# Performance work log

Measured on AMD Instinct MI355X. Metric: run time of the kernel, lower is better.

Reference implementation:

```python
"""Hybrid chunk-causal encoder trunk: DEPTH layers, each with parallel head groups (Hymba-style).

Each layer:
  h = RMSNorm(x)
  one combined input projection h @ w_in -> columns partitioned into
    group A (chunked gMLP spatial gating, 4 groups x 128 ch): u, v
    group B (differential attention, 4 heads): q (2 x 64 per head), k (2 x 64), v (128)
  A: u*(W_s RMSNorm(v) + b), W_s is 128x128 per group, block-lower-triangular at CHUNK granularity
  B: (softmax(q1 k1^T) - lambda softmax(q2 k2^T)) v, QK-norm, NoPE, chunk-causal mask, 128-query blocks
  per-group output RMSNorm, concat over groups, one output projection, residual add
  h = RMSNorm(x); gated MLP with causal depthwise conv (width 3) on the gate branch; residual add

Inputs: x (BATCH, SEQ, D_MODEL) float32 plus per-layer parameters stacked on a leading DEPTH axis.
Output: (BATCH, SEQ, D_MODEL).
"""
import math
import jax, jax.numpy as jnp
from jax import lax

D_MODEL = 1024
BATCH = 16
SEQ = 2048
DEPTH = 4

CHUNK = 64
MIX_WIDTH = D_MODEL
A_WIDTH = MIX_WIDTH // 2
B_WIDTH = MIX_WIDTH - A_WIDTH
A_HEADS = 4
A_HEAD_DIM = A_WIDTH // A_HEADS
SPATIAL_CHUNK = 128
DIFF_HEADS = 4
DIFF_HEAD_DIM = B_WIDTH // (2 * DIFF_HEADS)
Q_BLOCK = 128
D_FF = 2816
CONV_WIDTH = 3
EPS = 1e-6
IN_WIDTH = 2 * A_WIDTH + 3 * B_WIDTH


def rms_norm(x, w):
    xf = x.astype(jnp.float32)
    y = xf * lax.rsqrt(jnp.mean(xf * xf, axis=-1, keepdims=True) + EPS)
    return (y * w.astype(jnp.float32)).astype(x.dtype)


def chunk_causal_mask(q_pos, k_pos):
    return (k_pos[None, :] // CHUNK) <= (q_pos[:, None] // CHUNK)


def spatial_gating_unit(u, v, v_norm_w, w_s, b_s):
    bsz, seq, heads, dh = v.shape
    v = rms_norm(v, v_norm_w)
    n_chunks = seq // SPATIAL_CHUNK
    pos = jnp.arange(SPATIAL_CHUNK)
    mask = chunk_causal_mask(pos, pos)
    w = jnp.where(mask[None], w_s, jnp.zeros_like(w_s)).astype(v.dtype)
    vc = v.reshape(bsz, n_chunks, SPATIAL_CHUNK, heads, dh)
    mixed = jnp.einsum('hij,bnjhd->bnihd', w, vc) + b_s.T.astype(v.dtype)[None, None, :, :, None]
    return u * mixed.reshape(bsz, seq, heads, dh)


def diff_attention(q, k, v, lam):
    seq = q.shape[1]
    scale = DIFF_HEAD_DIM ** -0.5
    outs = []
    for qb in range(seq // Q_BLOCK):
        start, end = qb * Q_BLOCK, (qb + 1) * Q_BLOCK
        q_blk = q[:, start:end].astype(jnp.float32)
        k_blk = k[:, :end].astype(jnp.float32)
        s = jnp.einsum('bihcd,bjhcd->bhcij', q_blk, k_blk) * scale
        mask = chunk_causal_mask(jnp.arange(start, end), jnp.arange(end))
        s = jnp.where(mask, s, -jnp.inf)
        p = jax.nn.softmax(s, axis=-1)
        a = p[:, :, 0] - lam * p[:, :, 1]
        outs.append(jnp.einsum('bhij,bjhe->bihe', a, v[:, :end].astype(jnp.float32)))
    return jnp.concatenate(outs, axis=1).astype(v.dtype)


def causal_depthwise_conv(g, w, b):
    seq = g.shape[1]
    gp = jnp.pad(g, ((0, 0), (CONV_WIDTH - 1, 0), (0, 0)))
    out = b.astype(g.dtype)
    for tap in range(CONV_WIDTH):
        out = out + w[tap].astype(g.dtype) * gp[:, tap:tap + seq]
    return out


def hybrid_layer(x, layer_idx, norm_attn_w, w_in, gmlp_v_norm_w, spatial_w, spatial_b,
                 gmlp_out_norm_w, q_norm_w, k_norm_w, lambda_q1, lambda_k1, lambda_q2,
                 lambda_k2, diff_out_norm_w, w_out, norm_ffn_w, w_gate, w_up, conv_w,
                 conv_b, w_down):
    bsz, seq, _ = x.shape
    h = rms_norm(x, norm_attn_w)
    proj = h @ w_in
    splits = [A_WIDTH, 2 * A_WIDTH, 2 * A_WIDTH + B_WIDTH, 2 * A_WIDTH + 2 * B_WIDTH]
    a_u, a_v, b_q, b_k, b_v = jnp.split(proj, splits, axis=-1)

    a_u = jax.nn.gelu(a_u, approximate=False).reshape(bsz, seq, A_HEADS, A_HEAD_DIM)
    a_v = jax.nn.gelu(a_v, approximate=False).reshape(bsz, seq, A_HEADS, A_HEAD_DIM)
    a_out = spatial_gating_unit(a_u, a_v, gmlp_v_norm_w, spatial_w, spatial_b)
    a_out = rms_norm(a_out, gmlp_out_norm_w).reshape(bsz, seq, A_WIDTH)

    q = rms_norm(b_q.reshape(bsz, seq, DIFF_HEADS, 2, DIFF_HEAD_DIM), q_norm_w)
    k = rms_norm(b_k.reshape(bsz, seq, DIFF_HEADS, 2, DIFF_HEAD_DIM), k_norm_w)
    v = b_v.reshape(bsz, seq, DIFF_HEADS, 2 * DIFF_HEAD_DIM)
    lambda_init = 0.8 - 0.6 * math.exp(-0.3 * (layer_idx + 1))
    lam = (jnp.exp(jnp.sum(lambda_q1.astype(jnp.float32) * lambda_k1.astype(jnp.float32)))
           - jnp.exp(jnp.sum(lambda_q2.astype(jnp.float32) * lambda_k2.astype(jnp.float32)))
           + lambda_init)
    o = diff_attention(q, k, v, lam)
    b_out = (rms_norm(o, diff_out_norm_w) * (1.0 - lambda_init)).reshape(bsz, seq, B_WIDTH)

    x = x + jnp.concatenate([a_out, b_out], axis=-1) @ w_out

    h = rms_norm(x, norm_ffn_w)
    g = causal_depthwise_conv(h @ w_gate, conv_w, conv_b)
    f = jax.nn.silu(g) * (h @ w_up)
    return x + f @ w_down


def setup_inputs(seed: int = 0) -> dict:
    key = jax.random.key(seed)
    ks = jax.random.split(key, 20)
    f32 = jnp.float32
    L = DEPTH
    res_scale = (2 * DEPTH) ** -0.5

    def nrm(k, shape, scale):
        return jax.random.normal(k, shape, f32) * scale

    return {
        "x": nrm(ks[0], (BATCH, SEQ, D_MODEL), 1.0),
        "norm_attn_w": 1.0 + nrm(ks[1], (L, D_MODEL), 0.02),
        "w_in": nrm(ks[2], (L, D_MODEL, IN_WIDTH), D_MODEL ** -0.5),
        "gmlp_v_norm_w": 1.0 + nrm(ks[3], (L, A_HEADS, A_HEAD_DIM), 0.02),
        "spatial_w": nrm(ks[4], (L, A_HEADS, SPATIAL_CHUNK, SPATIAL_CHUNK), SPATIAL_CHUNK ** -0.5),
        "spatial_b": 1.0 + nrm(ks[5], (L, A_HEADS, SPATIAL_CHUNK), 0.02),
        "gmlp_out_norm_w": 1.0 + nrm(ks[6], (L, A_HEADS, A_HEAD_DIM), 0.02),
        "q_norm_w": 1.0 + nrm(ks[7], (L, DIFF_HEAD_DIM), 0.02),
        "k_norm_w": 1.0 + nrm(ks[8], (L, DIFF_HEAD_DIM), 0.02),
        "lambda_q1": nrm(ks[9], (L, DIFF_HEAD_DIM), 0.1),
        "lambda_k1": nrm(ks[10], (L, DIFF_HEAD_DIM), 0.1),
        "lambda_q2": nrm(ks[11], (L, DIFF_HEAD_DIM), 0.1),
        "lambda_k2": nrm(ks[12], (L, DIFF_HEAD_DIM), 0.1),
        "diff_out_norm_w": 1.0 + nrm(ks[13], (L, 2 * DIFF_HEAD_DIM), 0.02),
        "w_out": nrm(ks[14], (L, MIX_WIDTH, D_MODEL), MIX_WIDTH ** -0.5 * res_scale),
        "norm_ffn_w": 1.0 + nrm(ks[15], (L, D_MODEL), 0.02),
        "w_gate": nrm(ks[16], (L, D_MODEL, D_FF), D_MODEL ** -0.5),
        "w_up": nrm(ks[17], (L, D_MODEL, D_FF), D_MODEL ** -0.5),
        "conv_w": nrm(ks[18], (L, CONV_WIDTH, D_FF), CONV_WIDTH ** -0.5),
        "conv_b": nrm(jax.random.fold_in(ks[18], 1), (L, D_FF), 0.02),
        "w_down": nrm(ks[19], (L, D_FF, D_MODEL), D_FF ** -0.5 * res_scale),
    }


def reference(x, norm_attn_w, w_in, gmlp_v_norm_w, spatial_w, spatial_b, gmlp_out_norm_w,
              q_norm_w, k_norm_w, lambda_q1, lambda_k1, lambda_q2, lambda_k2,
              diff_out_norm_w, w_out, norm_ffn_w, w_gate, w_up, conv_w, conv_b, w_down):
    for layer in range(DEPTH):
        x = hybrid_layer(
            x, layer, norm_attn_w[layer], w_in[layer], gmlp_v_norm_w[layer], spatial_w[layer],
            spatial_b[layer], gmlp_out_norm_w[layer], q_norm_w[layer], k_norm_w[layer],
            lambda_q1[layer], lambda_k1[layer], lambda_q2[layer], lambda_k2[layer],
            diff_out_norm_w[layer], w_out[layer], norm_ffn_w[layer], w_gate[layer], w_up[layer],
            conv_w[layer], conv_b[layer], w_down[layer])
    return x
```

## Files before the change

### kernel.hip

```cpp
#include <hip/hip_runtime.h>
#include <hip/hip_cooperative_groups.h>
#include <cstdio>
#include <cmath>
#include <cstring>

typedef unsigned short bf16_t;
#define DI __device__ __forceinline__

constexpr int T_TOK = 32768, DM = 1024, SEQ = 2048, DFF = 2816, INW = 2560, NLAYER = 4;
constexpr float EPS = 1e-6f;
constexpr float QSCALE = 0.125f * 1.4426950408889634f;

constexpr size_t MiB = 1024ull * 1024ull;
constexpr size_t OFF_XB = 0;
constexpr size_t OFF_R = 64 * MiB;
constexpr size_t OFF_U = OFF_R, OFF_Q = OFF_R + 32 * MiB, OFF_KB = OFF_R + 64 * MiB, OFF_GVT = OFF_R + 96 * MiB, OFF_VT = OFF_R + 128 * MiB, OFF_MIX = OFF_R + 160 * MiB;
constexpr size_t OFF_F = OFF_R, OFF_GB = OFF_R + 176 * MiB, OFF_PB = OFF_R + 188 * MiB, OFF_UB = OFF_R + 200 * MiB;
constexpr size_t OFF_W = 288 * MiB, W_STRIDE = 24 * MiB;
constexpr size_t WO_IN = 0, WO_OUT = 5 * MiB, WO_GU = 7 * MiB, WO_DN = 18 * MiB, WO_SP = 23 * MiB + 512 * 1024;
constexpr size_t OFF_SS1 = 384 * MiB, OFF_SS2 = OFF_SS1 + 256 * 1024, OFF_SSV = OFF_SS2 + 256 * 1024;
constexpr size_t OFF_BAR = 385 * MiB + 512 * 1024;
constexpr size_t OFF_TMP1 = 386 * MiB, OFF_TMP2 = 418 * MiB;

DI int tid_opaque() { int t = threadIdx.x; asm volatile("" : "+v"(t)); return t; }
// ... 291 lines not shown
          ss += ((v0[0] * v0[0] + v0[1] * v0[1]) + (v0[2] * v0[2] + v0[3] * v0[3])) + ((v1[0] * v1[0] + v1[1] * v1[1]) + (v1[2] * v1[2] + v1[3] * v1[3])); }
        ss += __shfl_xor(ss, 16); ss += __shfl_xor(ss, 32); if (fq == 0) fx_add(SS + row, ss);
        asm volatile("" ::: "memory"); }
    } else {
      u32x4_t nb[2];
#pragma unroll
      for (int bj = 0; bj < 2; ++bj) nb[bj] = *(const u32x4_t*)(XB + (size_t)row0 * DM + col0 + bj * 128);
#pragma unroll
      for (int g = 0; g < 8; ++g) { const int ai = g >> 2, m = g & 3; const int row = row0 + ai * 128 + m * 16; const size_t ro = (size_t)row * DM + col0; float ss = 0.f;
        u32x4_t cbv[2];
#pragma unroll
        for (int bj = 0; bj < 2; ++bj) cbv[bj] = nb[bj];
        if (g < 7) { const int r2 = row0 + ((g + 1) >> 2) * 128 + ((g + 1) & 3) * 16;
#pragma unroll
          for (int bj = 0; bj < 2; ++bj) nb[bj] = *(const u32x4_t*)(XB + (size_t)r2 * DM + col0 + bj * 128); }
#pragma unroll
        for (int bj = 0; bj < 2; ++bj) { const u32x4_t c = cbv[bj];
          const f32x4 v0 = acc[ai][bj][m][0] + (f32x4){bflo(c.x), bfhi(c.x), bflo(c.y), bfhi(c.y)}, v1 = acc[ai][bj][m][1] + (f32x4){bflo(c.z), bfhi(c.z), bflo(c.w), bfhi(c.w)};
          if (out32) { *(f32x4*)(out32 + ro + bj * 128) = v0; *(f32x4*)(out32 + ro + bj * 128 + 4) = v1; }
          else { u32x4_t w; w.x = pk2(v0[0], v0[1]); w.y = pk2(v0[2], v0[3]); w.z = pk2(v1[0], v1[1]); w.w = pk2(v1[2], v1[3]); *(u32x4_t*)(XB + ro + bj * 128) = w;
            ss += ((v0[0] * v0[0] + v0[1] * v0[1]) + (v0[2] * v0[2] + v0[3] * v0[3])) + ((v1[0] * v1[0] + v1[1] * v1[1]) + (v1[2] * v1[2] + v1[3] * v1[3])); } }
        if (!out32) { ss += __shfl_xor(ss, 16); ss += __shfl_xor(ss, 32); if (fq == 0) fx_add(SS + row, ss); }
        asm volatile("" ::: "memory"); }
    }
  }
};
struct EpiA1 {
  static constexpr bool PERM = false, AFTER_DRAIN = false, TWICE = (PROBE_EPI_ACE != 0);
  const u64* SS1; bf16_t *U, *Q, *KB; const float *qw, *kw;
  DI void operator()(const f32x4 (&acc)[2][2][4][2], const Unit& u, int wr, int wc, int fr, int fq) const {
    const int row0 = u.pm * 256 + wr * 64 + fr, lc0 = wc * 64 + 8 * fq, region = u.pn >> 1;
    u64 rsv[8];
#pragma unroll
    for (int g = 0; g < 8; ++g) rsv[g] = SS1[row0 + (g >> 2) * 128 + (g & 3) * 16];
    if (region == 0) {
#pragma unroll
      for (int g = 0; g < 8; ++g) { const int ai = g >> 2, m = g & 3; const int row = row0 + ai * 128 + m * 16; const float rs = rs1024(rsv[g]);
#pragma unroll
        for (int bj = 0; bj < 2; ++bj) { const f32x4 a = acc[ai][bj][m][0] * rs, b = acc[ai][bj][m][1] * rs; u32x4_t w;
          w.x = pk2(gelu1(a[0]), gelu1(a[1])); w.y = pk2(gelu1(a[2]), gelu1(a[3])); w.z = pk2(gelu1(b[0]), gelu1(b[1])); w.w = pk2(gelu1(b[2]), gelu1(b[3]));
          *(u32x4_t*)(U + (size_t)row * 512 + u.pn * 256 + lc0 + 32 * bj) = w; } }
    } else {
      const bool isq = region == 1; const float* wp = (isq ? qw : kw) + 8 * fq; bf16_t* dst = (isq ? Q : KB) + (u.pn & 1) * 256 + lc0; const float sc = isq ? QSCALE : 1.0f;
      f32x4 wv[2][2];
#pragma unroll
      for (int bj = 0; bj < 2; ++bj)
#pragma unroll
        for (int n = 0; n < 2; ++n) wv[bj][n] = *(const f32x4*)(wp + 32 * bj + 4 * n);
#pragma unroll
      for (int g = 0; g < 8; ++g) { const int ai = g >> 2, m = g & 3; const int row = row0 + ai * 128 + m * 16; const float rs = rs1024(rsv[g]); float ss = 0.f; f32x4 v[2][2];
#pragma unroll
        for (int bj = 0; bj < 2; ++bj)
#pragma unroll
          for (int n = 0; n < 2; ++n) { v[bj][n] = acc[ai][bj][m][n] * rs; const f32x4 t = v[bj][n]; ss += (t[0] * t[0] + t[1] * t[1]) + (t[2] * t[2] + t[3] * t[3]); }
        ss += __shfl_xor(ss, 16); ss += __shfl_xor(ss, 32);
        const float r2 = rsqrtf(ss * (1.0f / 64.0f) + EPS) * sc;
#pragma unroll
        for (int bj = 0; bj < 2; ++bj) { const f32x4 a = v[bj][0] * r2 * wv[bj][0], b = v[bj][1] * r2 * wv[bj][1]; u32x4_t w;
          w.x = pk2(a[0], a[1]); w.y = pk2(a[2], a[3]); w.z = pk2(b[0], b[1]); w.w = pk2(b[2], b[3]);
          *(u32x4_t*)(dst + (size_t)row * 512 + 32 * bj) = w; } }
    }
  }
};
struct EpiA2 {
  static constexpr bool PERM = false, AFTER_DRAIN = false, TWICE = (PROBE_EPI_ACE != 0);
  const u64* SS1; bf16_t *GVT, *VT; u64* SSV;
  DI void operator()(const f32x4 (&acc)[2][2][4][2], const Unit& u, int wr, int wc, int fr, int fq) const {
    const int colbase = u.pn * 256 + wc * 32;
    f32x4 rs[2][2];
#pragma unroll
    for (int bj = 0; bj < 2; ++bj)
#pragma unroll
      for (int n = 0; n < 2; ++n) { const u64* sp = SS1 + colbase + bj * 128 + n * 16 + 4 * fq; rs[bj][n] = (f32x4){rs1024(sp[0]), rs1024(sp[1]), rs1024(sp[2]), rs1024(sp[3])}; }
    if (u.pm < 2) {
#pragma unroll
      for (int ai = 0; ai < 2; ++ai) { const int head = 2 * u.pm + ai;
#pragma unroll
        for (int bj = 0; bj < 2; ++bj)
#pragma unroll
          for (int n = 0; n < 2; ++n) { f32x4 sq = (f32x4){0.f, 0.f, 0.f, 0.f}; const int tok = colbase + bj * 128 + n * 16 + 4 * fq;
#pragma unroll
            for (int m = 0; m < 4; ++m) { const int row = u.pm * 256 + ai * 128 + wr * 64 + m * 16 + fr;
              const f32x4 a = acc[ai][bj][m][n] * rs[bj][n]; f32x4 g; g[0] = gelu1(a[0]); g[1] = gelu1(a[1]); g[2] = gelu1(a[2]); g[3] = gelu1(a[3]);
              u32x2_t w; w.x = pk2(g[0], g[1]); w.y = pk2(g[2], g[3]); *(u32x2_t*)(GVT + (size_t)row * T_TOK + tok) = w; sq += g * g; }
#pragma unroll
            for (int e = 0; e < 4; ++e) sq[e] = row_sum16(sq[e]);
            if (fr == 0) {
#pragma unroll
              for (int e = 0; e < 4; ++e) fx_add(SSV + (size_t)(tok + e) * 4 + head, sq[e]); }
            asm volatile("" ::: "memory"); } }
    } else {
#pragma unroll
      for (int ai = 0; ai < 2; ++ai)
#pragma unroll
        for (int m = 0; m < 4; ++m) { const int row = (u.pm - 2) * 256 + ai * 128 + wr * 64 + m * 16 + fr;
#pragma unroll
          for (int bj = 0; bj < 2; ++bj)
#pragma unroll
            for (int n = 0; n < 2; ++n) { const f32x4 a = acc[ai][bj][m][n] * rs[bj][n]; u32x2_t w; w.x = pk2(a[0], a[1]); w.y = pk2(a[2], a[3]);
              *(u32x2_t*)(VT + (size_t)row * T_TOK + colbase + bj * 128 + n * 16 + 8 * (fq & 1) + 4 * (fq >> 1)) = w; } }
    }
  }
};
struct EpiD {
  static constexpr bool PERM = false, AFTER_DRAIN = false, TWICE = (PROBE_EPI_D != 0);
  const u64* SS2; const float *cw, *cb; bf16_t* F; float *GB, *PB, *UB;
  DI void operator()(const f32x4 (&acc)[2][2][4][2], const Unit& u, int wr, int wc, int fr, int fq) const {
    const int cbase = u.pn * 128 + wc * 32 + 8 * fq;
    const int rb0 = u.pm * 256 + wr * 64;
    u64 rsv[8]; f32x4 w0[2], w1[2], w2[2], bb[2];
#pragma unroll
    for (int g = 0; g < 8; ++g) rsv[g] = SS2[rb0 + (g >> 2) * 128 + (g & 3) * 16 + fr];
#pragma unroll
    for (int n = 0; n < 2; ++n) { w0[n] = *(const f32x4*)(cw + cbase + 4 * n); w1[n] = *(const f32x4*)(cw + DFF + cbase + 4 * n); w2[n] = *(const f32x4*)(cw + 2 * DFF + cbase + 4 * n); bb[n] = *(const f32x4*)(cb + cbase + 4 * n); }
#pragma unroll
    for (int ai = 0; ai < 2; ++ai) {
      const int rb = rb0 + ai * 128, bd = rb >> 6;
      float rs[4];
#pragma unroll
      for (int m = 0; m < 4; ++m) rs[m] = rs1024(rsv[ai * 4 + m]);
      unsigned fo[4][4];
#pragma unroll
      for (int n = 0; n < 2; ++n) {
        const int cn = cbase + 4 * n;
        f32x4 pg, ug, gg; float fv[4][4];
#pragma unroll
        for (int e = 0; e < 4; ++e) {
          float G[4], r1[4], r2[4];
#pragma unroll
          for (int m = 0; m < 4; ++m) { G[m] = acc[ai][0][m][n][e] * rs[m]; r1[m] = dpp_ror1(G[m]); r2[m] = dpp_ror2(G[m]); }
#pragma unroll
          for (int m = 0; m < 4; ++m) {
            const float p1 = (fr >= 1) ? r1[m] : (m > 0 ? r1[m > 0 ? m - 1 : 0] : 0.f);
            const float p2 = (fr >= 2) ? r2[m] : (m > 0 ? r2[m > 0 ? m - 1 : 0] : 0.f);
            const float g = w2[n][e] * G[m] + w1[n][e] * p1 + w0[n][e] * p2 + bb[n][e];
            const float uv = acc[ai][1][m][n][e] * rs[m];
            if (m == 0) { pg[e] = g; ug[e] = uv; }
            if (m == 3) gg[e] = G[3];
            fv[m][e] = g * __builtin_amdgcn_rcpf(1.0f + __expf(-g)) * uv;
          }
        }
#pragma unroll
        for (int m = 0; m < 4; ++m) { fo[m][2 * n] = pk2(fv[m][0], fv[m][1]); fo[m][2 * n + 1] = pk2(fv[m][2], fv[m][3]); }
        if (fr < 2) { *(f32x4*)(PB + (size_t)(bd * 2 + fr) * DFF + cn) = pg; *(f32x4*)(UB + (size_t)(bd * 2 + fr) * DFF + cn) = ug; }
        if (fr >= 14) { *(f32x4*)(GB + (size_t)(bd * 2 + fr - 14) * DFF + cn) = gg; }
      }
#pragma unroll
      for (int m = 0; m < 4; ++m) {
        if (!(m == 0 && fr < 2)) { u32x4_t w; w.x = fo[m][0]; w.y = fo[m][1]; w.z = fo[m][2]; w.w = fo[m][3]; *(u32x4_t*)(F + (size_t)(rb + 16 * m + fr) * DFF + cbase) = w; }
      }
    }
  }
};
DI void fixup_phase(const LP& lp, unsigned char* ws) {
  const float *GB = (const float*)(ws + OFF_GB), *PB = (const float*)(ws + OFF_PB), *UB = (const float*)(ws + OFF_UB); bf16_t* F = (bf16_t*)(ws + OFF_F);
  const int gtid = blockIdx.x * 512 + tid_opaque(), gsz = gridDim.x * 512;
  for (int w = gtid; w < 512 * 2 * 704; w += gsz) {
    const int c = (w % 704) * 4, j = (w / 704) & 1, bd = w / 1408;
    f32x4 g = *(const f32x4*)(PB + (size_t)(bd * 2 + j) * DFF + c);
    if (bd & 31) { const f32x4 gm1 = *(const f32x4*)(GB + (size_t)((bd - 1) * 2 + 1) * DFF + c); const f32x4 w0 = *(const f32x4*)(lp.conv_w + c);
      if (j == 0) { const f32x4 gm2 = *(const f32x4*)(GB + (size_t)((bd - 1) * 2) * DFF + c); const f32x4 w1 = *(const f32x4*)(lp.conv_w + DFF + c); g += w1 * gm1 + w0 * gm2; }
      else g += w0 * gm1; }
    const f32x4 uv = *(const f32x4*)(UB + (size_t)(bd * 2 + j) * DFF + c); float f[4];
#pragma unroll
    for (int e = 0; e < 4; ++e) f[e] = g[e] * __builtin_amdgcn_rcpf(1.0f + __expf(-g[e])) * uv[e];
    u32x2_t o; o.x = pk2(f[0], f[1]); o.y = pk2(f[2], f[3]);
    *(u32x2_t*)(F + (size_t)(bd * 64 + j) * DFF + c) = o;
  }
}

DI void spatial_phase(const LP& lp, unsigned char* ws, LAS unsigned char* lds) {
  const bf16_t *U = (const bf16_t*)(ws + OFF_U), *GVT = (const bf16_t*)(ws + OFF_GVT); const u64* SSV = (const u64*)(ws + OFF_SSV); bf16_t* MIX = (bf16_t*)(ws + OFF_MIX);
  constexpr int TB = 32768;
  LAS float* sr = (LAS float*)(lds + 2 * TB);
  const int tid = tid_opaque(), lane = tid & 63, w = __builtin_amdgcn_readfirstlane(tid >> 6), l15 = lane & 15, kq = lane >> 4;
#define SP_STAGE(item, buf) do { const int h_ = (item) & 3, t_ = ((item) >> 2) * 128; _Pragma("unroll") for (int i = 0; i < 4; ++i) { const int P = (w * 4 + i) * 64 + lane, row = P >> 4, pc = (P & 15) ^ (row & 15); \
    __builtin_amdgcn_global_load_lds((const unsigned*)(GVT + (size_t)(h_ * 128 + row) * T_TOK + t_ + pc * 8), (LAS unsigned*)(lds + (buf) * TB + (w * 4 + i) * 1024), 16, 0, 0); } } while (0)
  LAS float* vn_l = sr + 128; LAS float* on_l = vn_l + 512; LAS float* sb_l = on_l + 512;
  int it = blockIdx.x, buf = 0;
  if (it < 1024) SP_STAGE(it, 0);
  { const float a = lp.v_norm_w[tid], b = lp.out_norm_w[tid], c = lp.sp_b[tid]; vn_l[tid] = a; on_l[tid] = b; sb_l[tid] = c; }
  asm volatile("s_waitcnt vmcnt(0)" ::: "memory");
  __syncthreads();
  const int x_lane = l15 * 256 + ((kq ^ l15) << 4);
  const int i0 = 16 * w, nks = (w < 4) ? 2 : 4;
  u32x4_t rawN[4]; u32x2_t urN[8]; u64 ssvN = 0ull;
#define SP_LOADREGS(item) do { const int h_ = (item) & 3, t_ = ((item) >> 2) * 128; \
    _Pragma("unroll") for (int ks = 0; ks < 4; ++ks) rawN[ks] = (ks < nks) ? *(const u32x4_t*)(lp.Wsp + (size_t)(h_ * 128 + i0 + l15) * 128 + ks * 32 + kq * 8) : (u32x4_t){0u, 0u, 0u, 0u}; \
    _Pragma("unroll") for (int dt = 0; dt < 8; ++dt) urN[dt] = *(const u32x2_t*)(U + (size_t)(t_ + i0 + l15) * 512 + h_ * 128 + 16 * dt + 4 * kq); \
    ssvN = (tid < 128) ? SSV[(size_t)(t_ + tid) * 4 + h_] : 0ull; } while (0)
  if (it < 1024) SP_LOADREGS(it);
  for (; it < 1024; it += gridDim.x, buf ^= 1) {
    const int h = it & 3, tok0 = (it >> 2) * 128, irow = tok0 + i0 + l15;
    u32x4_t raw[4]; u32x2_t ur[8];
#pragma unroll
    for (int ks = 0; ks < 4; ++ks) raw[ks] = rawN[ks];
#pragma unroll
    for (int dt = 0; dt < 8; ++dt) ur[dt] = urN[dt];
    const u64 ssv = ssvN;
    const float bias = sb_l[h * 128 + i0 + l15];
    const int nit = it + gridDim.x;
    if (nit < 1024) { SP_STAGE(nit, buf ^ 1); SP_LOADREGS(nit); }
    if (tid < 128) sr[tid] = rsqrtf(fx2f(ssv) * (1.0f / 128.0f) + EPS);
    __syncthreads();
    bf16x8 yf[4];
#pragma unroll
    for (int ks = 0; ks < 4; ++ks) { const LAS float* sp = sr + ks * 32 + kq * 8; const u32x4_t r = raw[ks]; u32x4_t o;
      o.x = pk2(bflo(r.x) * sp[0], bfhi(r.x) * sp[1]); o.y = pk2(bflo(r.y) * sp[2], bfhi(r.y) * sp[3]); o.z = pk2(bflo(r.z) * sp[4], bfhi(r.z) * sp[5]); o.w = pk2(bflo(r.w) * sp[6], bfhi(r.w) * sp[7]);
      yf[ks] = __builtin_bit_cast(bf16x8, o); }
    const LAS unsigned char* tb = lds + buf * TB;
    float o[8][4]; float ss = 0.f;
#pragma unroll
    for (int dt = 0; dt < 8; ++dt) {
      f32x4 acc = (f32x4){0.f, 0.f, 0.f, 0.f};
#pragma unroll
      for (int ks = 0; ks < 4; ++ks) if (ks < nks) {
        const bf16x8 xf = *(const LAS bf16x8*)(tb + dt * 4096 + (x_lane ^ (ks << 6)));
        acc = __builtin_amdgcn_mfma_f32_16x16x32_bf16(xf, yf[ks], acc, 0, 0, 0); }
      const int d0 = 16 * dt + 4 * kq; const f32x4 wv = *(const LAS f32x4*)(vn_l + h * 128 + d0);
      o[dt][0] = bflo(ur[dt].x) * (acc[0] * wv[0] + bias); o[dt][1] = bfhi(ur[dt].x) * (acc[1] * wv[1] + bias); o[dt][2] = bflo(ur[dt].y) * (acc[2] * wv[2] + bias); o[dt][3] = bfhi(ur[dt].y) * (acc[3] * wv[3] + bias);
      ss += (o[dt][0] * o[dt][0] + o[dt][1] * o[dt][1]) + (o[dt][2] * o[dt][2] + o[dt][3] * o[dt][3]);
    }
    ss += __shfl_xor(ss, 16); ss += __shfl_xor(ss, 32);
    const float rs = rsqrtf(ss * (1.0f / 128.0f) + EPS);
#pragma unroll
    for (int dt = 0; dt < 8; ++dt) { const int d0 = 16 * dt + 4 * kq; const f32x4 wo = *(const LAS f32x4*)(on_l + h * 128 + d0);
      u32x2_t q; q.x = pk2(o[dt][0] * rs * wo[0], o[dt][1] * rs * wo[1]); q.y = pk2(o[dt][2] * rs * wo[2], o[dt][3] * rs * wo[3]);
      *(u32x2_t*)(MIX + (size_t)irow * 1024 + h * 128 + d0) = q; }
    asm volatile("s_waitcnt vmcnt(8)" ::: "memory");
    __syncthreads();
  }
#undef SP_STAGE
#undef SP_LOADREGS
}

DI void attn_phase(const MParams& p, int l, LAS unsigned char* lds) {
  unsigned char* ws = p.ws;
  const bf16_t *Q = (const bf16_t*)(ws + OFF_Q), *KB = (const bf16_t*)(ws + OFF_KB), *VT = (const bf16_t*)(ws + OFF_VT); bf16_t* MIX = (bf16_t*)(ws + OFF_MIX);
  constexpr int KBUF = 16384, VBUF = 16384, STG = KBUF + VBUF, QOFF = 3 * STG;
  static_assert(QOFF + 65536 <= LDS_BYTES, "attention LDS");
  const unsigned sv0 = __builtin_amdgcn_readfirstlane(((volatile LAS unsigned*)(lds + 131072))[0]), sv1 = __builtin_amdgcn_readfirstlane(((volatile LAS unsigned*)(lds + 131072))[1]), sv2 = __builtin_amdgcn_readfirstlane(((volatile LAS unsigned*)(lds + 131072))[2]);
  __syncthreads();
  const float lambda_init = 0.8f - 0.6f * expf(-0.3f * (float)(l + 1));
  const float* dnw = p.in[13] + l * 128;
#pragma unroll 1
  for (int pi = blockIdx.x; pi < 256; pi += gridDim.x) {
    const int b = pi >> 4, h = (pi >> 2) & 3, j = pi & 3;
#pragma unroll 1
    for (int it = 0; it < 2; ++it) {
      const int tid = tid_opaque(), lane = tid & 63, w = __builtin_amdgcn_readfirstlane(tid >> 6), l31 = lane & 31, hh = lane >> 5;
      const int qb = it ? j : 7 - j, t0 = b * 2048 + 256 * qb, ntl = 4 * qb + 4, ntw = 4 * qb + (w >> 1) + 1;
#pragma unroll
      for (int i = 0; i < 8; ++i) { const int P = (w * 8 + i) * 64 + lane, row = P >> 4, pos = P & 15, pc = pos ^ (row & 15);
        __builtin_amdgcn_global_load_lds((const unsigned*)(Q + (size_t)(t0 + row) * 512 + h * 128 + pc * 8), (LAS unsigned*)(lds + QOFF + (w * 8 + i) * 1024), 16, 0, 0); }
      const bf16_t* kbase = KB + (size_t)(b * 2048) * 512 + h * 128; const bf16_t* vbase = VT + (size_t)(h * 128) * T_TOK + b * 2048;
      int koff[2], voff[2];
#pragma unroll
      for (int i = 0; i < 2; ++i) { const int P = (w * 2 + i) * 64 + lane; { const int row = P >> 4, pos = P & 15, pc = pos ^ (row & 15); koff[i] = row * 512 + pc * 8; }
        { const int row = P >> 3, pos = P & 7, pc = pos ^ ((row >> 1) & 7); voff[i] = row * T_TOK + pc * 8; } }
#define ATT_STAGE(kt, buf) do { _Pragma("unroll") for (int i = 0; i < 2; ++i) { \
        __builtin_amdgcn_global_load_lds((const unsigned*)(kbase + (size_t)(kt) * (64 * 512) + koff[i]), (LAS unsigned*)(lds + (buf) * STG + (w * 2 + i) * 1024), 16, 0, 0); \
        __builtin_amdgcn_global_load_lds((const unsigned*)(vbase + (kt) * 64 + voff[i]), (LAS unsigned*)(lds + (buf) * STG + KBUF + (w * 2 + i) * 1024), 16, 0, 0); } } while (0)
#define ATT_STAGE_AT(kt, soff) do { _Pragma("unroll") for (int i = 0; i < 2; ++i) { \
        __builtin_amdgcn_global_load_lds((const unsigned*)(kbase + (size_t)(kt) * (64 * 512) + koff[i]), (LAS unsigned*)(lds + (soff) + (w * 2 + i) * 1024), 16, 0, 0); \
        __builtin_amdgcn_global_load_lds((const unsigned*)(vbase + (kt) * 64 + voff[i]), (LAS unsigned*)(lds + (soff) + KBUF + (w * 2 + i) * 1024), 16, 0, 0); } } while (0)
      ATT_STAGE(0, 0);
      if (ntl > 1) { ATT_STAGE(1, 1); asm volatile("s_waitcnt vmcnt(4)" ::: "memory"); } else asm volatile("s_waitcnt vmcnt(0)" ::: "memory");
      __syncthreads();
      int st_cur = 0, st_pre = 2 * STG;
      f32x16 O[2][4];
#pragma unroll
      for (int c = 0; c < 2; ++c)
#pragma unroll
        for (int bk = 0; bk < 4; ++bk)
#pragma unroll
          for (int i = 0; i < 16; ++i) O[c][bk][i] = 0.f;
      float lsum[2] = {0.f, 0.f};
      const int qr = 32 * w + l31;
      int k_lane = l31 * 256 + ((hh ^ (l31 & 15)) << 4), q_lane = QOFF + qr * 256 + ((hh ^ (qr & 15)) << 4), v_lane = KBUF + l31 * 128 + ((hh ^ ((l31 >> 1) & 7)) << 4);
#pragma unroll 1
      for (int kt = 0; kt < ntl; ++kt) {
        if (kt + 2 < ntl) ATT_STAGE_AT(kt + 2, st_pre);
        if (kt < ntw) {
          asm volatile("" : "+v"(k_lane), "+v"(q_lane), "+v"(v_lane));
          const LAS unsigned char* tb = lds + st_cur;
#pragma unroll
          for (int kb = 0; kb < 2; ++kb) {
            bf16x8 pf[2][2];
#pragma unroll
            for (int c = 0; c < 2; ++c) {
              f32x16 S;
#pragma unroll
              for (int i = 0; i < 16; ++i) S[i] = 0.f;
#pragma unroll
              for (int ks = 0; ks < 4; ++ks) {
                const int xo = (c * 8 + ks * 2) << 4;
                const bf16x8 qf = *(const LAS bf16x8*)(lds + (q_lane ^ xo));
                const bf16x8 kf = *(const LAS bf16x8*)(tb + (k_lane ^ xo) + kb * 8192);
                S = __builtin_amdgcn_mfma_f32_32x32x16_bf16(kf, qf, S, 0, 0, 0);
              }
              float ls = 0.f;
#pragma unroll
              for (int hs = 0; hs < 2; ++hs) { u32x4_t pw;
#pragma unroll
                for (int t = 0; t < 4; ++t) { const float a = __builtin_amdgcn_exp2f(S[8 * hs + 2 * t]), bq = __builtin_amdgcn_exp2f(S[8 * hs + 2 * t + 1]); ls += a + bq; pw[t] = pk2(a, bq); }
                pf[c][hs] = __builtin_bit_cast(bf16x8, pw); }
              lsum[c] += ls;
              __builtin_amdgcn_sched_barrier(0);
            }
#pragma unroll
            for (int bk = 0; bk < 4; ++bk) {
              const bf16x8 v0 = *(const LAS bf16x8*)(tb + (v_lane ^ ((2 * kb) << 5)) + bk * 4096);
              const bf16x8 v1 = *(const LAS bf16x8*)(tb + (v_lane ^ ((2 * kb + 1) << 5)) + bk * 4096);
              O[0][bk] = __builtin_amdgcn_mfma_f32_32x32x16_bf16(v0, pf[0][0], O[0][bk], 0, 0, 0);
              O[1][bk] = __builtin_amdgcn_mfma_f32_32x32x16_bf16(v0, pf[1][0], O[1][bk], 0, 0, 0);
              O[0][bk] = __builtin_amdgcn_mfma_f32_32x32x16_bf16(v1, pf[0][1], O[0][bk], 0, 0, 0);
              O[1][bk] = __builtin_amdgcn_mfma_f32_32x32x16_bf16(v1, pf[1][1], O[1][bk], 0, 0, 0);
              __builtin_amdgcn_sched_barrier(0);
            }
          }
        }
        if (kt + 2 < ntl) asm volatile("s_waitcnt vmcnt(4)" ::: "memory"); else asm volatile("s_waitcnt vmcnt(0)" ::: "memory");
        __syncthreads();
        st_pre = st_cur; st_cur = (st_cur == 2 * STG) ? 0 : st_cur + STG;
      }
#undef ATT_STAGE
#undef ATT_STAGE_AT
      const int tid2 = tid_opaque(), lane2 = tid2 & 63, w2 = __builtin_amdgcn_readfirstlane(tid2 >> 6), hh2 = lane2 >> 5, qr2 = 32 * w2 + (lane2 & 31);
      float lam;
      { const float* q1 = p.in[9] + l * 64; const float* k1 = p.in[10] + l * 64; const float* q2 = p.in[11] + l * 64; const float* k2 = p.in[12] + l * 64;
        float a = q1[lane2] * k1[lane2], bq = q2[lane2] * k2[lane2]; a = wave_sum(a); bq = wave_sum(bq); lam = expf(a) - expf(bq) + lambda_init; }
      float l1 = lsum[0], l2 = lsum[1]; l1 += __shfl_xor(l1, 32); l2 += __shfl_xor(l2, 32);
      const float inv1 = 1.0f / l1, inv2 = lam / l2; float ss = 0.f;
#pragma unroll
      for (int bk = 0; bk < 4; ++bk)
#pragma unroll
        for (int i = 0; i < 16; ++i) { const float o = O[0][bk][i] * inv1 - O[1][bk][i] * inv2; O[0][bk][i] = o; ss += o * o; }
      ss += __shfl_xor(ss, 32);
      const float rs = rsqrtf(ss * (1.0f / 128.0f) + EPS) * (1.0f - lambda_init);
      bf16_t* orow = MIX + (size_t)(t0 + qr2) * 1024 + 512 + h * 128;
#pragma unroll
      for (int bk = 0; bk < 4; ++bk)
#pragma unroll
        for (int g = 0; g < 4; ++g) { const int dv0 = 32 * bk + 8 * g + 4 * hh2; const f32x4 wv = *(const f32x4*)(dnw + dv0);
          u32x2_t q; q.x = pk2(O[0][bk][4 * g] * rs * wv[0], O[0][bk][4 * g + 1] * rs * wv[1]); q.y = pk2(O[0][bk][4 * g + 2] * rs * wv[2], O[0][bk][4 * g + 3] * rs * wv[3]);
          *(u32x2_t*)(orow + dv0) = q; }
    }
  }
  __syncthreads();
  if (threadIdx.x == 0) { volatile LAS unsigned* stw = (volatile LAS unsigned*)(lds + 131072); stw[0] = sv0; stw[1] = sv1; stw[2] = sv2; }
  __syncthreads();
}


#define XB_TMO      128
#define XB_XCNT(j)  (256  + 64 * (j))
#define XB_XSUB(j)  (1280 + 64 * (j))
#define XB_XGEN(j)  (2304 + 64 * (j))
#define XB_TOP      3328
#define XB_TOPGEN   3392
#define XCD_BAR_WORDS 3456
#define XB_SPIN_CAP (1u << 18)

__device__ __forceinline__ unsigned xb_ld(unsigned* p)              { return __hip_atomic_load(p, __ATOMIC_RELAXED, __HIP_MEMORY_SCOPE_AGENT); }
__device__ __forceinline__ unsigned xb_add(unsigned* p, unsigned v) { return __hip_atomic_fetch_add(p, v, __ATOMIC_RELAXED, __HIP_MEMORY_SCOPE_AGENT); }
__device__ __forceinline__ unsigned xb_xcc_id() { return (unsigned)__builtin_amdgcn_s_getreg((3 << 11) | 20) & 0xFu; }
#define XB_SPIN(cond, bar) do { unsigned _sp = 0; while (cond) { __builtin_amdgcn_s_sleep(1); \
    if ((++_sp & 255u) == 0u) { if (xb_ld(&(bar)[XB_TMO])) break; if (_sp > XB_SPIN_CAP) { atomicAdd(&(bar)[XB_TMO], 1u); break; } } } } while (0)

struct XcdBarrier {
    unsigned* bar; unsigned x;
    volatile LAS unsigned* st;
};

__device__ __forceinline__ XcdBarrier xcd_barrier_post(unsigned* bar, volatile LAS unsigned* st) {
    XcdBarrier b; b.bar = bar; b.x = xb_xcc_id(); b.st = st;
    if (threadIdx.x == 0) (void)xb_add(&bar[XB_XCNT(b.x)], 1u);
    return b;
}
__device__ __forceinline__ void xcd_barrier_complete(unsigned* bar, unsigned x, unsigned& nloc, unsigned& nx) {
    const unsigned G = gridDim.x * gridDim.y * gridDim.z;
    unsigned sum, cnt, mine, sp = 0u;
    for (;;) {
        sum = 0u; cnt = 0u; mine = 0u;
#pragma unroll
        for (unsigned j = 0; j < 16; ++j) { const unsigned c = xb_ld(&bar[XB_XCNT(j)]); sum += c; cnt += (c > 0u) ? 1u : 0u; mine = (j == x) ? c : mine; }
        if (sum == G) break;
        __builtin_amdgcn_s_sleep(1);
        if ((++sp & 255u) == 0u) { if (xb_ld(&bar[XB_TMO])) break; if (sp > XB_SPIN_CAP) { atomicAdd(&bar[XB_TMO], 1u); break; } }
    }
    nloc = mine > 0u ? mine : 1u; nx = cnt > 0u ? cnt : 1u;
}

__device__ __forceinline__ void xcd_barrier(const XcdBarrier& b) {
    asm volatile("s_waitcnt vmcnt(0)" ::: "memory");
    __syncthreads();
    if (threadIdx.x == 0) {
        unsigned* bar = b.bar;
        __builtin_amdgcn_s_waitcnt(0);
        unsigned nloc = b.st[0], nx = b.st[1];
        if (nloc == 0u) { xcd_barrier_complete(bar, b.x, nloc, nx); b.st[0] = nloc; b.st[1] = nx; }
        const unsigned old = xb_add(&bar[XB_XSUB(b.x)], 1u);
        const unsigned gen = old / nloc;
        if (old + 1u == (gen + 1u) * nloc) {
            __builtin_amdgcn_fence(__ATOMIC_RELEASE, "agent");
            asm volatile("s_waitcnt vmcnt(0)" ::: "memory");
            const unsigned og = xb_add(&bar[XB_TOP], 1u);
            const unsigned tg = og / nx;
            if (og + 1u == (tg + 1u) * nx) xb_add(&bar[XB_TOPGEN], 1u);
            else XB_SPIN(xb_ld(&bar[XB_TOPGEN]) == tg, bar);
            __builtin_amdgcn_fence(__ATOMIC_ACQUIRE, "agent");
            xb_add(&bar[XB_XGEN(b.x)], 1u);
            asm volatile("s_waitcnt vmcnt(0)" ::: "memory");
        } else {
            XB_SPIN(xb_ld(&bar[XB_XGEN(b.x)]) == gen, bar);
            __builtin_amdgcn_fence(__ATOMIC_ACQUIRE, "agent");
            asm volatile("s_waitcnt vmcnt(0)" ::: "memory");
        }
    }
    __syncthreads();
}

DI void zero_u64(u64* p, int n) { for (int i = blockIdx.x * 512 + tid_opaque(); i < n; i += gridDim.x * 512) p[i] = 0ull; }

#if PROBE_EPI_ACE
typedef DupOrder OrderACE;
#else
typedef pg8::StaticOrder OrderACE;
#endif
DI void phaseA(const MParams& p, int l, LAS unsigned char* lds) {
  unsigned char* ws = p.ws; const bf16_t* XB = (const bf16_t*)(ws + OFF_XB); const bf16_t* WinT = (const bf16_t*)(ws + OFF_W + (size_t)l * W_STRIDE + WO_IN); const u64* SS1 = (const u64*)(ws + OFF_SS1);
  zero_u64((u64*)(ws + OFF_SS2), T_TOK);
  { pg8::Gemm g{XB, WinT, T_TOK, 1536, DM}; OrderACE S; S.init(T_TOK, 1536, gridDim.x, blockIdx.x);
    EpiA1 E{SS1, (bf16_t*)(ws + OFF_U), (bf16_t*)(ws + OFF_Q), (bf16_t*)(ws + OFF_KB), p.in[7] + l * 64, p.in[8] + l * 64}; pg8::gemm_phase<EpiA1, OrderACE>(lds, g, S, E); }
  { pg8::Gemm g{WinT + (size_t)1536 * DM, XB, 1024, T_TOK, DM}; OrderACE S; S.init(1024, T_TOK, gridDim.x, blockIdx.x);
    EpiA2 E{SS1, (bf16_t*)(ws + OFF_GVT), (bf16_t*)(ws + OFF_VT), (u64*)(ws + OFF_SSV)}; pg8::gemm_phase<EpiA2, OrderACE>(lds, g, S, E); }
}
DI void phaseCE(const MParams& p, int l, bool isC, LAS unsigned char* lds) {
  unsigned char* ws = p.ws; const unsigned char* wb = ws + OFF_W + (size_t)l * W_STRIDE;
  if (isC) zero_u64((u64*)(ws + OFF_SS1), T_TOK);
  pg8::Gemm g{(const bf16_t*)(ws + (isC ? OFF_MIX : OFF_F)), (const bf16_t*)(wb + (isC ? WO_OUT : WO_DN)), T_TOK, DM, isC ? DM : DFF}; OrderACE S; S.init(T_TOK, DM, gridDim.x, blockIdx.x);
  EpiResid E{(isC && l == 0) ? p.in[0] : nullptr, (!isC && l == NLAYER - 1) ? p.out : nullptr, (bf16_t*)(ws + OFF_XB), (u64*)(ws + (isC ? OFF_SS2 : OFF_SS1))}; pg8::gemm_phase<EpiResid, OrderACE>(lds, g, S, E);
}
DI void phaseD(const MParams& p, int l, LAS unsigned char* lds) {
  unsigned char* ws = p.ws;
  zero_u64((u64*)(ws + OFF_SSV), T_TOK * 4);
  pg8::Gemm g{(const bf16_t*)(ws + OFF_XB), (const bf16_t*)(ws + OFF_W + (size_t)l * W_STRIDE + WO_GU), T_TOK, 2 * DFF, DM};
#if PROBE_EPI_D
  DupOrder S;
#else
  pg8::StaticOrder S;
#endif
  S.init(T_TOK, 2 * DFF, gridDim.x, blockIdx.x);
  EpiD E{(const u64*)(ws + OFF_SS2), p.in[18] + (size_t)l * 3 * DFF, p.in[19] + (size_t)l * DFF, (bf16_t*)(ws + OFF_F), (float*)(ws + OFF_GB), (float*)(ws + OFF_PB), (float*)(ws + OFF_UB)};
#if PROBE_EPI_D
  pg8::gemm_phase<EpiD, DupOrder>(lds, g, S, E);
#else
  pg8::gemm_phase<EpiD, pg8::StaticOrder>(lds, g, S, E);
#endif
}

__global__ void __launch_bounds__(512) k_run(MParams p) {
  extern __shared__ __attribute__((aligned(16))) unsigned char lds_raw[];
  LAS unsigned char* lds = (LAS unsigned char*)lds_raw;
  cg::grid_group grid = cg::this_grid();
  if (threadIdx.x < 4) ((LAS unsigned*)(lds + 131072))[threadIdx.x] = 0u;
  __syncthreads();
  XcdBarrier xbar = xcd_barrier_post((unsigned*)(p.ws + OFF_BAR), (volatile LAS unsigned*)(lds + 131072));
  if (p.ph_lo < 0) grid.sync();
  for (int ph = p.ph_lo; ph < p.ph_hi; ++ph) {
    for (int rep = 0; rep < 1 + ((PROBE_MASK >> (ph == 0 ? 6 : (ph - 1) % 6)) & 1); ++rep) {
    if (ph == 0) { if (EN_MASK & 1) prologue(p, lds); }
    else {
      const int l = (ph - 1) / 6, s = (ph - 1) % 6;
      if (s == 0) { if (EN_MASK & 2) phaseA(p, l, lds); }
      else if (s == 1) { if (EN_MASK & 4) attn_phase(p, l, lds); if (EN_MASK & 8) { const LP lp = make_lp(p, l); spatial_phase(lp, p.ws, lds); } }
      else if (s == 2 || s == 5) { if (EN_MASK & 16) phaseCE(p, l, s == 2, lds); }
      else if (s == 3) { if (EN_MASK & 32) phaseD(p, l, lds); }
      else { if (EN_MASK & 64) { const LP lp = make_lp(p, l); fixup_phase(lp, p.ws); } }
    }
    }
    if (ph + 1 < p.ph_hi) xcd_barrier(xbar);
  }
}

extern "C" void kernel_launch(void* const* d_in, const int* in_sizes, int n_in, void* d_out, int out_size, void* d_ws, size_t ws_size, hipStream_t stream) {
  static int grid_blocks = 0;
  if (!grid_blocks) {
    (void)hipFuncSetAttribute((const void*)k_run, hipFuncAttributeMaxDynamicSharedMemorySize, LDS_BYTES);
    int dev = 0, cus = 0, per_cu = 0; (void)hipGetDevice(&dev); (void)hipDeviceGetAttribute(&cus, hipDeviceAttributeMultiprocessorCount, dev);
    (void)hipOccupancyMaxActiveBlocksPerMultiprocessor(&per_cu, (const void*)k_run, 512, LDS_BYTES); if (per_cu < 1) per_cu = 1;
    grid_blocks = cus * per_cu; if (grid_blocks > 256) grid_blocks = 256;
  }
  MParams mp; memset(&mp, 0, sizeof(mp));
  for (int i = 0; i < 21; ++i) mp.in[i] = (const float*)d_in[i];
  mp.out = (float*)d_out; mp.ws = (unsigned char*)d_ws; mp.ph_lo = 0; mp.ph_hi = 1 + 6 * NLAYER;
  (void)hipMemsetAsync((unsigned char*)d_ws + OFF_BAR, 0, 3456 * sizeof(unsigned), stream);
  void* args[] = {&mp};
  hipError_t e = hipLaunchCooperativeKernel((const void*)k_run, dim3(grid_blocks), dim3(512), args, LDS_BYTES, stream);
  if (e != hipSuccess) fprintf(stderr, "cooperative launch failed: %s (grid %d)\n", hipGetErrorString(e), grid_blocks);
}
```

Baseline: 4.408 ms.

## Partition work per XCD and use XCD-local barriers between dependent phases

Assigns each block a virtual CU index derived from its XCD id and arrival rank. When the grid is exactly 256 blocks evenly spread over 8 XCDs, the GEMM, attention, spatial, fixup and zeroing phases are remapped so each XCD processes a contiguous token slice. Most inter-phase grid barriers then become XCD-local barriers, and full barriers are kept only after the residual GEMM phases. This targets the cost of device-wide synchronisation and cross-XCD cache traffic. The risk is subtle correctness dependence on the data partition and on the extra barrier counters.

```diff
diff --git a/kernel.hip b/kernel.hip
--- a/kernel.hip
+++ b/kernel.hip
@@ -467,10 +467,10 @@
     }
   }
 };
-DI void fixup_phase(const LP& lp, unsigned char* ws) {
+DI void fixup_phase(const LP& lp, unsigned char* ws, int vcu, int loc) {
   const float *GB = (const float*)(ws + OFF_GB), *PB = (const float*)(ws + OFF_PB), *UB = (const float*)(ws + OFF_UB); bf16_t* F = (bf16_t*)(ws + OFF_F);
-  const int gtid = blockIdx.x * 512 + tid_opaque(), gsz = gridDim.x * 512;
-  for (int w = gtid; w < 512 * 2 * 704; w += gsz) {
+  const int t_ = tid_opaque(); const int w0 = loc ? (vcu >> 5) * 90112 + (vcu & 31) * 512 + t_ : blockIdx.x * 512 + t_, wend = loc ? ((vcu >> 5) + 1) * 90112 : 512 * 2 * 704, gsz = loc ? 32 * 512 : gridDim.x * 512;
+  for (int w = w0; w < wend; w += gsz) {
     const int c = (w % 704) * 4, j = (w / 704) & 1, bd = w / 1408;
     f32x4 g = *(const f32x4*)(PB + (size_t)(bd * 2 + j) * DFF + c);
     if (bd & 31) { const f32x4 gm1 = *(const f32x4*)(GB + (size_t)((bd - 1) * 2 + 1) * DFF + c); const f32x4 w0 = *(const f32x4*)(lp.conv_w + c);
@@ -484,7 +484,7 @@
   }
 }
 
-DI void spatial_phase(const LP& lp, unsigned char* ws, LAS unsigned char* lds) {
+DI void spatial_phase(const LP& lp, unsigned char* ws, LAS unsigned char* lds, int vcu, int loc) {
   const bf16_t *U = (const bf16_t*)(ws + OFF_U), *GVT = (const bf16_t*)(ws + OFF_GVT); const u64* SSV = (const u64*)(ws + OFF_SSV); bf16_t* MIX = (bf16_t*)(ws + OFF_MIX);
   constexpr int TB = 32768;
   LAS float* sr = (LAS float*)(lds + 2 * TB);
@@ -492,8 +492,9 @@
 #define SP_STAGE(item, buf) do { const int h_ = (item) & 3, t_ = ((item) >> 2) * 128; _Pragma("unroll") for (int i = 0; i < 4; ++i) { const int P = (w * 4 + i) * 64 + lane, row = P >> 4, pc = (P & 15) ^ (row & 15); \
     __builtin_amdgcn_global_load_lds((const unsigned*)(GVT + (size_t)(h_ * 128 + row) * T_TOK + t_ + pc * 8), (LAS unsigned*)(lds + (buf) * TB + (w * 4 + i) * 1024), 16, 0, 0); } } while (0)
   LAS float* vn_l = sr + 128; LAS float* on_l = vn_l + 512; LAS float* sb_l = on_l + 512;
-  int it = blockIdx.x, buf = 0;
-  if (it < 1024) SP_STAGE(it, 0);
+  const int it_step = loc ? 1 : (int)gridDim.x, it_end = loc ? vcu * 4 + 4 : 1024;
+  int it = loc ? vcu * 4 : (int)blockIdx.x, buf = 0;
+  if (it < it_end) SP_STAGE(it, 0);
   { const float a = lp.v_norm_w[tid], b = lp.out_norm_w[tid], c = lp.sp_b[tid]; vn_l[tid] = a; on_l[tid] = b; sb_l[tid] = c; }
   asm volatile("s_waitcnt vmcnt(0)" ::: "memory");
   __syncthreads();
@@ -504,8 +505,8 @@
     _Pragma("unroll") for (int ks = 0; ks < 4; ++ks) rawN[ks] = (ks < nks) ? *(const u32x4_t*)(lp.Wsp + (size_t)(h_ * 128 + i0 + l15) * 128 + ks * 32 + kq * 8) : (u32x4_t){0u, 0u, 0u, 0u}; \
     _Pragma("unroll") for (int dt = 0; dt < 8; ++dt) urN[dt] = *(const u32x2_t*)(U + (size_t)(t_ + i0 + l15) * 512 + h_ * 128 + 16 * dt + 4 * kq); \
     ssvN = (tid < 128) ? SSV[(size_t)(t_ + tid) * 4 + h_] : 0ull; } while (0)
-  if (it < 1024) SP_LOADREGS(it);
-  for (; it < 1024; it += gridDim.x, buf ^= 1) {
+  if (it < it_end) SP_LOADREGS(it);
+  for (; it < it_end; it += it_step, buf ^= 1) {
     const int h = it & 3, tok0 = (it >> 2) * 128, irow = tok0 + i0 + l15;
     u32x4_t raw[4]; u32x2_t ur[8];
 #pragma unroll
@@ -514,8 +515,8 @@
     for (int dt = 0; dt < 8; ++dt) ur[dt] = urN[dt];
     const u64 ssv = ssvN;
     const float bias = sb_l[h * 128 + i0 + l15];
-    const int nit = it + gridDim.x;
-    if (nit < 1024) { SP_STAGE(nit, buf ^ 1); SP_LOADREGS(nit); }
+    const int nit = it + it_step;
+    if (nit < it_end) { SP_STAGE(nit, buf ^ 1); SP_LOADREGS(nit); }
     if (tid < 128) sr[tid] = rsqrtf(fx2f(ssv) * (1.0f / 128.0f) + EPS);
     __syncthreads();
     bf16x8 yf[4];
@@ -549,17 +550,17 @@
 #undef SP_LOADREGS
 }
 
-DI void attn_phase(const MParams& p, int l, LAS unsigned char* lds) {
+DI void attn_phase(const MParams& p, int l, LAS unsigned char* lds, int vcu) {
   unsigned char* ws = p.ws;
   const bf16_t *Q = (const bf16_t*)(ws + OFF_Q), *KB = (const bf16_t*)(ws + OFF_KB), *VT = (const bf16_t*)(ws + OFF_VT); bf16_t* MIX = (bf16_t*)(ws + OFF_MIX);
   constexpr int KBUF = 16384, VBUF = 16384, STG = KBUF + VBUF, QOFF = 3 * STG;
   static_assert(QOFF + 65536 <= LDS_BYTES, "attention LDS");
-  const unsigned sv0 = __builtin_amdgcn_readfirstlane(((volatile LAS unsigned*)(lds + 131072))[0]), sv1 = __builtin_amdgcn_readfirstlane(((volatile LAS unsigned*)(lds + 131072))[1]), sv2 = __builtin_amdgcn_readfirstlane(((volatile LAS unsigned*)(lds + 131072))[2]);
+  const unsigned sv0 = __builtin_amdgcn_readfirstlane(((volatile LAS unsigned*)(lds + 131072))[0]), sv1 = __builtin_amdgcn_readfirstlane(((volatile LAS unsigned*)(lds + 131072))[1]), sv2 = __builtin_amdgcn_readfirstlane(((volatile LAS unsigned*)(lds + 131072))[2]), sv3 = __builtin_amdgcn_readfirstlane(((volatile LAS unsigned*)(lds + 131072))[3]);
   __syncthreads();
   const float lambda_init = 0.8f - 0.6f * expf(-0.3f * (float)(l + 1));
   const float* dnw = p.in[13] + l * 128;
 #pragma unroll 1
-  for (int pi = blockIdx.x; pi < 256; pi += gridDim.x) {
+  for (int pi = vcu; pi < 256; pi += gridDim.x) {
     const int b = pi >> 4, h = (pi >> 2) & 3, j = pi & 3;
 #pragma unroll 1
     for (int it = 0; it < 2; ++it) {
@@ -663,7 +664,7 @@
     }
   }
   __syncthreads();
-  if (threadIdx.x == 0) { volatile LAS unsigned* stw = (volatile LAS unsigned*)(lds + 131072); stw[0] = sv0; stw[1] = sv1; stw[2] = sv2; }
+  if (threadIdx.x == 0) { volatile LAS unsigned* stw = (volatile LAS unsigned*)(lds + 131072); stw[0] = sv0; stw[1] = sv1; stw[2] = sv2; stw[3] = sv3; }
   __syncthreads();
 }
 
@@ -690,7 +691,7 @@
 
 __device__ __forceinline__ XcdBarrier xcd_barrier_post(unsigned* bar, volatile LAS unsigned* st) {
     XcdBarrier b; b.bar = bar; b.x = xb_xcc_id(); b.st = st;
-    if (threadIdx.x == 0) (void)xb_add(&bar[XB_XCNT(b.x)], 1u);
+    if (threadIdx.x == 0) st[2] = xb_add(&bar[XB_XCNT(b.x)], 1u);
     return b;
 }
 __device__ __forceinline__ void xcd_barrier_complete(unsigned* bar, unsigned x, unsigned& nloc, unsigned& nx) {
@@ -736,37 +737,56 @@
     __syncthreads();
 }
 
-DI void zero_u64(u64* p, int n) { for (int i = blockIdx.x * 512 + tid_opaque(); i < n; i += gridDim.x * 512) p[i] = 0ull; }
-
-#if PROBE_EPI_ACE
-typedef DupOrder OrderACE;
-#else
+#define XB_LSUB(j)  (3456 + 64 * (j))
+#define XB_LGEN(j)  (4480 + 64 * (j))
+#define XB_ALL_WORDS 5504
+__device__ __forceinline__ void xcd_local_barrier(const XcdBarrier& b) {
+    asm volatile("s_waitcnt vmcnt(0)" ::: "memory");
+    __syncthreads();
+    if (threadIdx.x == 0) {
+        unsigned* bar = b.bar;
+        __builtin_amdgcn_s_waitcnt(0);
+        const unsigned nloc = b.st[0];
+        const unsigned old = xb_add(&bar[XB_LSUB(b.x)], 1u);
+        const unsigned gen = old / nloc;
+        if (old + 1u == (gen + 1u) * nloc) xb_add(&bar[XB_LGEN(b.x)], 1u);
+        else XB_SPIN(xb_ld(&bar[XB_LGEN(b.x)]) == gen, bar);
+        __builtin_amdgcn_fence(__ATOMIC_ACQUIRE, "agent");
+        asm volatile("s_waitcnt vmcnt(0)" ::: "memory");
+    }
+    __syncthreads();
+}
+
+DI void zero_u64(u64* p, int n, int vcu, int loc) {
+  const int t = tid_opaque();
+  if (loc) { const int per = n >> 3; u64* q = p + (size_t)(vcu >> 5) * per; for (int i = (vcu & 31) * 512 + t; i < per; i += 32 * 512) __hip_atomic_store(q + i, 0ull, __ATOMIC_RELAXED, __HIP_MEMORY_SCOPE_AGENT); }
+  else for (int i = blockIdx.x * 512 + t; i < n; i += gridDim.x * 512) __hip_atomic_store(p + i, 0ull, __ATOMIC_RELAXED, __HIP_MEMORY_SCOPE_AGENT);
+}
 typedef pg8::StaticOrder OrderACE;
-#endif
-DI void phaseA(const MParams& p, int l, LAS unsigned char* lds) {
+DI void phaseA(const MParams& p, int l, LAS unsigned char* lds, int cx, int vcu, int loc) {
   unsigned char* ws = p.ws; const bf16_t* XB = (const bf16_t*)(ws + OFF_XB); const bf16_t* WinT = (const bf16_t*)(ws + OFF_W + (size_t)l * W_STRIDE + WO_IN); const u64* SS1 = (const u64*)(ws + OFF_SS1);
-  zero_u64((u64*)(ws + OFF_SS2), T_TOK);
-  { pg8::Gemm g{XB, WinT, T_TOK, 1536, DM}; OrderACE S; S.init(T_TOK, 1536, gridDim.x, blockIdx.x);
+  zero_u64((u64*)(ws + OFF_SS2), T_TOK, vcu, loc);
+  { pg8::Gemm g{XB, WinT, T_TOK, 1536, DM}; OrderACE S; S.init(T_TOK, 1536, gridDim.x, cx);
     EpiA1 E{SS1, (bf16_t*)(ws + OFF_U), (bf16_t*)(ws + OFF_Q), (bf16_t*)(ws + OFF_KB), p.in[7] + l * 64, p.in[8] + l * 64}; pg8::gemm_phase<EpiA1, OrderACE>(lds, g, S, E); }
-  { pg8::Gemm g{WinT + (size_t)1536 * DM, XB, 1024, T_TOK, DM}; OrderACE S; S.init(1024, T_TOK, gridDim.x, blockIdx.x);
+  { pg8::Gemm g{WinT + (size_t)1536 * DM, XB, 1024, T_TOK, DM}; OrderACE S; S.init(1024, T_TOK, gridDim.x, cx);
     EpiA2 E{SS1, (bf16_t*)(ws + OFF_GVT), (bf16_t*)(ws + OFF_VT), (u64*)(ws + OFF_SSV)}; pg8::gemm_phase<EpiA2, OrderACE>(lds, g, S, E); }
 }
-DI void phaseCE(const MParams& p, int l, bool isC, LAS unsigned char* lds) {
+DI void phaseCE(const MParams& p, int l, bool isC, LAS unsigned char* lds, int cx, int vcu, int loc) {
   unsigned char* ws = p.ws; const unsigned char* wb = ws + OFF_W + (size_t)l * W_STRIDE;
-  if (isC) zero_u64((u64*)(ws + OFF_SS1), T_TOK);
-  pg8::Gemm g{(const bf16_t*)(ws + (isC ? OFF_MIX : OFF_F)), (const bf16_t*)(wb + (isC ? WO_OUT : WO_DN)), T_TOK, DM, isC ? DM : DFF}; OrderACE S; S.init(T_TOK, DM, gridDim.x, blockIdx.x);
+  if (isC) zero_u64((u64*)(ws + OFF_SS1), T_TOK, vcu, loc);
+  pg8::Gemm g{(const bf16_t*)(ws + (isC ? OFF_MIX : OFF_F)), (const bf16_t*)(wb + (isC ? WO_OUT : WO_DN)), T_TOK, DM, isC ? DM : DFF}; OrderACE S; S.init(T_TOK, DM, gridDim.x, cx);
   EpiResid E{(isC && l == 0) ? p.in[0] : nullptr, (!isC && l == NLAYER - 1) ? p.out : nullptr, (bf16_t*)(ws + OFF_XB), (u64*)(ws + (isC ? OFF_SS2 : OFF_SS1))}; pg8::gemm_phase<EpiResid, OrderACE>(lds, g, S, E);
 }
-DI void phaseD(const MParams& p, int l, LAS unsigned char* lds) {
+DI void phaseD(const MParams& p, int l, LAS unsigned char* lds, int cx, int vcu, int loc) {
   unsigned char* ws = p.ws;
-  zero_u64((u64*)(ws + OFF_SSV), T_TOK * 4);
+  zero_u64((u64*)(ws + OFF_SSV), T_TOK * 4, vcu, loc);
   pg8::Gemm g{(const bf16_t*)(ws + OFF_XB), (const bf16_t*)(ws + OFF_W + (size_t)l * W_STRIDE + WO_GU), T_TOK, 2 * DFF, DM};
 #if PROBE_EPI_D
   DupOrder S;
 #else
   pg8::StaticOrder S;
 #endif
-  S.init(T_TOK, 2 * DFF, gridDim.x, blockIdx.x);
+  S.init(T_TOK, 2 * DFF, gridDim.x, cx);
   EpiD E{(const u64*)(ws + OFF_SS2), p.in[18] + (size_t)l * 3 * DFF, p.in[19] + (size_t)l * DFF, (bf16_t*)(ws + OFF_F), (float*)(ws + OFF_GB), (float*)(ws + OFF_PB), (float*)(ws + OFF_UB)};
 #if PROBE_EPI_D
   pg8::gemm_phase<EpiD, DupOrder>(lds, g, S, E);
@@ -784,18 +804,30 @@
   XcdBarrier xbar = xcd_barrier_post((unsigned*)(p.ws + OFF_BAR), (volatile LAS unsigned*)(lds + 131072));
   if (p.ph_lo < 0) grid.sync();
   for (int ph = p.ph_lo; ph < p.ph_hi; ++ph) {
-    for (int rep = 0; rep < 1 + ((PROBE_MASK >> (ph == 0 ? 6 : (ph - 1) % 6)) & 1); ++rep) {
-    if (ph == 0) { if (EN_MASK & 1) prologue(p, lds); }
-    else {
-      const int l = (ph - 1) / 6, s = (ph - 1) % 6;
-      if (s == 0) { if (EN_MASK & 2) phaseA(p, l, lds); }
-      else if (s == 1) { if (EN_MASK & 4) attn_phase(p, l, lds); if (EN_MASK & 8) { const LP lp = make_lp(p, l); spatial_phase(lp, p.ws, lds); } }
-      else if (s == 2 || s == 5) { if (EN_MASK & 16) phaseCE(p, l, s == 2, lds); }
-      else if (s == 3) { if (EN_MASK & 32) phaseD(p, l, lds); }
-      else { if (EN_MASK & 64) { const LP lp = make_lp(p, l); fixup_phase(lp, p.ws); } }
-    }
-    }
-    if (ph + 1 < p.ph_hi) xcd_barrier(xbar);
+    const volatile LAS unsigned* stw = (const volatile LAS unsigned*)(lds + 131072);
+    const int loc = (ph > 0) ? (int)__builtin_amdgcn_readfirstlane(stw[3]) : 0, rk = (int)__builtin_amdgcn_readfirstlane(stw[2]);
+#define RUN_PHASES(LOC, CX, VCU) do { const int l = (ph - 1) / 6, s = (ph - 1) % 6; \
+      if (s == 0) phaseA(p, l, lds, (CX), (VCU), (LOC)); \
+      else if (s == 1) { attn_phase(p, l, lds, (VCU)); const LP lp = make_lp(p, l); spatial_phase(lp, p.ws, lds, (VCU), (LOC)); } \
+      else if (s == 2 || s == 5) phaseCE(p, l, s == 2, lds, (CX), (VCU), (LOC)); \
+      else if (s == 3) phaseD(p, l, lds, (CX), (VCU), (LOC)); \
+      else { const LP lp = make_lp(p, l); fixup_phase(lp, p.ws, (VCU), (LOC)); } } while (0)
+    if (ph == 0) prologue(p, lds);
+    else if (loc) RUN_PHASES(1, rk * 8 + (int)xbar.x, (int)xbar.x * 32 + rk);
+    else RUN_PHASES(0, (int)blockIdx.x, (int)blockIdx.x);
+#undef RUN_PHASES
+    if (ph + 1 < p.ph_hi) {
+      const int sx = (ph - 1) % 6;
+      if (ph == 0 || !loc || sx == 2 || sx == 5) {
+        xcd_barrier(xbar);
+        if (ph == 0) {
+          if (threadIdx.x == 0) { unsigned ok = (gridDim.x == 256u) ? 1u : 0u;
+            for (unsigned j = 0; j < 16; ++j) { const unsigned c = xb_ld(&xbar.bar[XB_XCNT(j)]); if (c != (j < 8 ? 32u : 0u)) ok = 0u; }
+            ((volatile LAS unsigned*)(lds + 131072))[3] = ok; }
+          __syncthreads();
+        }
+      } else xcd_local_barrier(xbar);
+    }
   }
 }
 
@@ -810,7 +842,7 @@
   MParams mp; memset(&mp, 0, sizeof(mp));
   for (int i = 0; i < 21; ++i) mp.in[i] = (const float*)d_in[i];
   mp.out = (float*)d_out; mp.ws = (unsigned char*)d_ws; mp.ph_lo = 0; mp.ph_hi = 1 + 6 * NLAYER;
-  (void)hipMemsetAsync((unsigned char*)d_ws + OFF_BAR, 0, 3456 * sizeof(unsigned), stream);
+  (void)hipMemsetAsync((unsigned char*)d_ws + OFF_BAR, 0, 5504 * sizeof(unsigned), stream);
   void* args[] = {&mp};
   hipError_t e = hipLaunchCooperativeKernel((const void*)k_run, dim3(grid_blocks), dim3(512), args, LDS_BYTES, stream);
   if (e != hipSuccess) fprintf(stderr, "cooperative launch failed: %s (grid %d)\n", hipGetErrorString(e), grid_blocks);
```

Result: no change. 4.380 ms (-0.6%).
